# Kernel optimization log

Hardware: AMD Instinct MI355X
Metric: run time of the kernel (lower is better)

## Reference

```python
"""One layer of a hybrid decoder trunk with parallel head groups (Hymba-style).

Inputs:
  x : (BATCH, SEQ, D_MODEL) residual stream
  p : (DEPTH, BATCH, SEQ, PLE_DIM) per-layer input embeddings
  plus per-layer parameters stacked over a leading DEPTH axis.
Output: (BATCH, SEQ, D_MODEL).

Per layer:
  xn = RMSNorm(h)
  z  = xn @ W_in  -> [q | k | v | gate_attn | u_ssm | gate_ssm]
  attention heads : QK-norm, NoPE, causal LongNet mixture of dilated sliding windows
                    (128,1),(512,4),(2048,16), merged per position by softmax denominators,
                    times SiLU(gate_attn)
  S5 channel groups: 16 channels per group -> 64-dim complex diagonal state (ZOH),
                    associative scan, Re(C x) + D u, GELU + GLU, times SiLU(gate_ssm)
  h  = h + concat(attn, ssm) @ W_out
  h  = h + sigmoid(RMSNorm(h) @ W_g) * (p[i] @ W_p)
"""
import math
import jax, jax.numpy as jnp
from jax import lax

D_MODEL = 1024
BATCH = 16
SEQ = 2048
DEPTH = 1

PLE_DIM = 256
HEAD_DIM = 64
ATTN_WIDTH = D_MODEL // 2
ATTN_HEADS = ATTN_WIDTH // HEAD_DIM
SSM_WIDTH = D_MODEL - ATTN_WIDTH
SSM_GROUP = 16
SSM_GROUPS = SSM_WIDTH // SSM_GROUP
SSM_STATE = 64
MIX_WIDTH = ATTN_WIDTH + SSM_WIDTH
IN_WIDTH = 4 * ATTN_WIDTH + 2 * SSM_WIDTH
DILATED_CONFIGS = ((128, 1), (512, 4), (2048, 16))
BLOCK_Q = 128
EPS = 1e-6
DT_MIN = 1e-3
DT_MAX = 1e-1


def rms_norm(x, gain):
    xf = x.astype(jnp.float32)
    y = xf * lax.rsqrt(jnp.mean(xf * xf, axis=-1, keepdims=True) + EPS) * gain.astype(jnp.float32)
    return y.astype(x.dtype)


def banded_causal_attention(q, k, v, w):
    """q,k,v: (N, L, Dh) float32. Query i attends keys j with i-w <= j <= i.
    Returns out (N, L, Dh) and log softmax denominator (N, L)."""
    n, l, dh = q.shape
    nb = -(-l // BLOCK_Q)
    lp = nb * BLOCK_Q
    nk = BLOCK_Q + w
    qb = jnp.pad(q, ((0, 0), (0, lp - l), (0, 0))).reshape(n, nb, BLOCK_Q, dh)
    kp = jnp.pad(k, ((0, 0), (w, lp - l), (0, 0)))
    vp = jnp.pad(v, ((0, 0), (w, lp - l), (0, 0)))
    block_start = jnp.arange(nb) * BLOCK_Q
    idx = block_start[:, None] + jnp.arange(nk)[None, :]
    kb = kp[:, idx]
    vb = vp[:, idx]
    s = jnp.einsum('nbqd,nbkd->nbqk', qb, kb)
    qi = jnp.arange(BLOCK_Q)[:, None]
    kj = jnp.arange(nk)[None, :]
    key_pos = block_start[:, None, None] + kj[None] - w
    valid = (kj >= qi)[None] & (kj <= qi + w)[None] & (key_pos >= 0)
    s = jnp.where(valid[None], s, -jnp.inf)
    m = jnp.max(s, axis=-1, keepdims=True)
    e = jnp.exp(s - m)
    den = jnp.sum(e, axis=-1)
    o = jnp.einsum('nbqk,nbkd->nbqd', e, vb) / den[..., None]
    lse = m[..., 0] + jnp.log(den)
    return o.reshape(n, lp, dh)[:, :l], lse.reshape(n, lp)[:, :l]


def dilated_window_attention(q, k, v, window, dilation):
    """q,k,v: (B, S, H, Dh). Query t attends t, t-d, t-2d, ... down to t-window.
    Keys are gathered by stride: positions are split into residue classes mod d."""
    b, s, h, dh = q.shape
    l = s // dilation
    w = window // dilation

    def to_classes(t):
        return t.reshape(b, l, dilation, h, dh).transpose(0, 2, 3, 1, 4).reshape(b * dilation * h, l, dh)

    o, lse = banded_causal_attention(to_classes(q), to_classes(k), to_classes(v), w)
    o = o.reshape(b, dilation, h, l, dh).transpose(0, 3, 1, 2, 4).reshape(b, s, h, dh)
    lse = lse.reshape(b, dilation, h, l).transpose(0, 3, 1, 2).reshape(b, s, h)
    return o, lse


def dilated_mixture_attention(q, k, v, q_gain, k_gain):
    """q,k,v: (B, S, ATTN_WIDTH). QK-norm, NoPE, LongNet mixture of dilations."""
    b, s, _ = q.shape

    def heads(t):
        return t.reshape(b, s, ATTN_HEADS, HEAD_DIM).astype(jnp.float32)

    qh = rms_norm(heads(q), q_gain) * (HEAD_DIM ** -0.5)
    kh = rms_norm(heads(k), k_gain)
    vh = heads(v)
    outs, lses = [], []
    for window, dilation in DILATED_CONFIGS:
        o, lse = dilated_window_attention(qh, kh, vh, window, dilation)
        outs.append(o)
        lses.append(lse)
    wts = jax.nn.softmax(jnp.stack(lses), axis=0)
    o = jnp.sum(wts[..., None] * jnp.stack(outs), axis=0)
    return o.reshape(b, s, ATTN_WIDTH).astype(q.dtype)


def s5_glu(u, lam_re, lam_im, log_dt, b_re, b_im, c_re, c_im, d_skip, w_glu, b_glu):
    """u: (B, S, SSM_WIDTH). S5 MIMO diagonal complex SSM per group of 16 channels."""
    f32 = jnp.float32
    bsz, s, _ = u.shape
    uf = u.astype(f32)
    ug = uf.reshape(bsz, s, SSM_GROUPS, SSM_GROUP)
    lam_re = lam_re.astype(f32); lam_im = lam_im.astype(f32)
    dt = jnp.exp(log_dt.astype(f32))[:, None]
    mag = jnp.exp(lam_re * dt)
    a_re = mag * jnp.cos(lam_im * dt)
    a_im = mag * jnp.sin(lam_im * dt)
    den = lam_re * lam_re + lam_im * lam_im
    num_re = a_re - 1.0
    coef_re = (num_re * lam_re + a_im * lam_im) / den
    coef_im = (a_im * lam_re - num_re * lam_im) / den
    b_re = b_re.astype(f32); b_im = b_im.astype(f32)
    bb_re = coef_re[..., None] * b_re - coef_im[..., None] * b_im
    bb_im = coef_re[..., None] * b_im + coef_im[..., None] * b_re
    bu_re = jnp.einsum('bsgc,gnc->bsgn', ug, bb_re)
    bu_im = jnp.einsum('bsgc,gnc->bsgn', ug, bb_im)
    ar = jnp.broadcast_to(a_re, bu_re.shape)
    ai = jnp.broadcast_to(a_im, bu_re.shape)

    def combine(left, right):
        ar1, ai1, br1, bi1 = left
        ar2, ai2, br2, bi2 = right
        return (ar2 * ar1 - ai2 * ai1,
                ar2 * ai1 + ai2 * ar1,
                ar2 * br1 - ai2 * bi1 + br2,
                ar2 * bi1 + ai2 * br1 + bi2)

    _, _, xr, xi = lax.associative_scan(combine, (ar, ai, bu_re, bu_im), axis=1)
    y = (jnp.einsum('bsgn,gcn->bsgc', xr, c_re.astype(f32))
         - jnp.einsum('bsgn,gcn->bsgc', xi, c_im.astype(f32))).reshape(bsz, s, SSM_WIDTH)
    y = y + d_skip.astype(f32) * uf
    yg = jax.nn.gelu(y, approximate=False)
    out = yg * jax.nn.sigmoid(yg @ w_glu.astype(f32) + b_glu.astype(f32))
    return out.astype(u.dtype)


def setup_inputs(seed: int = 0) -> dict:
    key = jax.random.key(seed)
    ks = jax.random.split(key, 24)
    f32 = jnp.float32
    nrm = lambda k, shape, scale: jax.random.normal(k, shape, f32) * scale
    x = nrm(ks[0], (BATCH, SEQ, D_MODEL), 1.0)
    p = nrm(ks[1], (DEPTH, BATCH, SEQ, PLE_DIM), 1.0)
    mix_norm = 1.0 + nrm(ks[2], (DEPTH, D_MODEL), 0.02)
    w_in = nrm(ks[3], (DEPTH, D_MODEL, IN_WIDTH), D_MODEL ** -0.5)
    q_norm = 1.0 + nrm(ks[4], (DEPTH, HEAD_DIM), 0.02)
    k_norm = 1.0 + nrm(ks[5], (DEPTH, HEAD_DIM), 0.02)
    n_idx = jnp.arange(SSM_STATE, dtype=f32)
    lambda_re = -0.5 + nrm(ks[6], (DEPTH, SSM_GROUPS, SSM_STATE), 0.01)
    lambda_im = math.pi * n_idx + nrm(ks[7], (DEPTH, SSM_GROUPS, SSM_STATE), 0.01)
    log_dt = jax.random.uniform(ks[8], (DEPTH, SSM_GROUPS), f32, math.log(DT_MIN), math.log(DT_MAX))
    b_re = nrm(ks[9], (DEPTH, SSM_GROUPS, SSM_STATE, SSM_GROUP), (2.0 * SSM_GROUP) ** -0.5)
    b_im = nrm(ks[10], (DEPTH, SSM_GROUPS, SSM_STATE, SSM_GROUP), (2.0 * SSM_GROUP) ** -0.5)
    c_re = nrm(ks[11], (DEPTH, SSM_GROUPS, SSM_GROUP, SSM_STATE), (2.0 * SSM_STATE) ** -0.5)
    c_im = nrm(ks[12], (DEPTH, SSM_GROUPS, SSM_GROUP, SSM_STATE), (2.0 * SSM_STATE) ** -0.5)
    d_skip = nrm(ks[13], (DEPTH, SSM_WIDTH), 1.0)
    w_glu = nrm(ks[14], (DEPTH, SSM_WIDTH, SSM_WIDTH), SSM_WIDTH ** -0.5)
    b_glu = nrm(ks[15], (DEPTH, SSM_WIDTH), 0.02)
    w_out = nrm(ks[16], (DEPTH, MIX_WIDTH, D_MODEL), MIX_WIDTH ** -0.5)
    ple_norm = 1.0 + nrm(ks[17], (DEPTH, D_MODEL), 0.02)
    w_ple_gate = nrm(ks[18], (DEPTH, D_MODEL, D_MODEL), D_MODEL ** -0.5)
    w_ple_proj = nrm(ks[19], (DEPTH, PLE_DIM, D_MODEL), PLE_DIM ** -0.5)
    return {"x": x, "p": p, "mix_norm": mix_norm, "w_in": w_in, "q_norm": q_norm,
            "k_norm": k_norm, "lambda_re": lambda_re, "lambda_im": lambda_im, "log_dt": log_dt,
            "b_re": b_re, "b_im": b_im, "c_re": c_re, "c_im": c_im, "d_skip": d_skip,
            "w_glu": w_glu, "b_glu": b_glu, "w_out": w_out, "ple_norm": ple_norm,
            "w_ple_gate": w_ple_gate, "w_ple_proj": w_ple_proj}


def reference(x, p, mix_norm, w_in, q_norm, k_norm, lambda_re, lambda_im, log_dt,
              b_re, b_im, c_re, c_im, d_skip, w_glu, b_glu, w_out, ple_norm,
              w_ple_gate, w_ple_proj):
    A = ATTN_WIDTH
    splits = [A, 2 * A, 3 * A, 4 * A, 4 * A + SSM_WIDTH]
    h = x
    for i in range(DEPTH):
        xn = rms_norm(h, mix_norm[i])
        z = xn @ w_in[i]
        q, k, v, gate_a, u, gate_s = jnp.split(z, splits, axis=-1)
        attn = dilated_mixture_attention(q, k, v, q_norm[i], k_norm[i]) * jax.nn.silu(gate_a)
        ssm = s5_glu(u, lambda_re[i], lambda_im[i], log_dt[i], b_re[i], b_im[i], c_re[i],
                     c_im[i], d_skip[i], w_glu[i], b_glu[i]) * jax.nn.silu(gate_s)
        h = h + jnp.concatenate([attn, ssm], axis=-1) @ w_out[i]
        gate = jax.nn.sigmoid(rms_norm(h, ple_norm[i]) @ w_ple_gate[i])
        h = h + gate * (p[i] @ w_ple_proj[i])
    return h
```

## Files before the change

kernel.hip:

```cpp
#include <hip/hip_runtime.h>
#include <hip/hip_cooperative_groups.h>
#include <cstdio>
#include <cstdint>
namespace cg = cooperative_groups;

#ifndef N_LAUNCH
#define N_LAUNCH 1
#endif

typedef unsigned short bf16_t;
typedef short bf16x8 __attribute__((ext_vector_type(8)));
typedef float f32x4 __attribute__((ext_vector_type(4)));
typedef unsigned u32x4 __attribute__((ext_vector_type(4)));

constexpr int NB = 16, SEQ = 2048, DM = 1024, T = NB * SEQ, AW = 512, NH = 8, HD = 64, NG = 32, NS = 64, GC = 16, PLE = 256, INW = 3072;
constexpr float EPS = 1e-6f;
constexpr float QSCALE = 0.125f * 1.4426950408889634f;

constexpr size_t MiB = 1u << 20;
constexpr size_t WS_CTL = 0;
constexpr size_t WS_WINT = 1 * MiB, WS_WGLUT = 7 * MiB, WS_WOUTT = 8 * MiB, WS_WGT = 10 * MiB, WS_WPT = 12 * MiB;
constexpr size_t WS_RRMSX = 13 * MiB, WS_RRMSH = 13 * MiB + 256 * 1024;
constexpr size_t WS_DEN = 14 * MiB;
constexpr size_t WS_SSPART = 17 * MiB;
// ... 632 lines not shown

__device__ __forceinline__ XcdBarrier xcd_barrier_post(unsigned* bar, volatile LAS unsigned* st) {
    XcdBarrier b; b.bar = bar; b.x = xb_xcc_id(); b.st = st;
    if (threadIdx.x == 0) (void)xb_add(&bar[XB_XCNT(b.x)], 1u);
    return b;
}
__device__ __forceinline__ void xcd_barrier_complete(unsigned* bar, unsigned x, unsigned& nloc, unsigned& nx) {
    const unsigned G = gridDim.x * gridDim.y * gridDim.z;
    unsigned sum, cnt, mine, sp = 0u;
    for (;;) {
        sum = 0u; cnt = 0u; mine = 0u;
#pragma unroll
        for (unsigned j = 0; j < 16; ++j) { const unsigned c = xb_ld(&bar[XB_XCNT(j)]); sum += c; cnt += (c > 0u) ? 1u : 0u; mine = (j == x) ? c : mine; }
        if (sum == G) break;
        __builtin_amdgcn_s_sleep(1);
        if ((++sp & 255u) == 0u) { if (xb_ld(&bar[XB_TMO])) break; if (sp > XB_SPIN_CAP) { atomicAdd(&bar[XB_TMO], 1u); break; } }
    }
    nloc = mine > 0u ? mine : 1u; nx = cnt > 0u ? cnt : 1u;
}

__device__ __forceinline__ void xcd_barrier(const XcdBarrier& b) {
    asm volatile("s_waitcnt vmcnt(0)" ::: "memory");
    wg_sync();
    if (threadIdx.x == 0) {
        unsigned* bar = b.bar;
        __builtin_amdgcn_s_waitcnt(0);
        unsigned nloc = b.st[0], nx = b.st[1];
        if (nloc == 0u) { xcd_barrier_complete(bar, b.x, nloc, nx); b.st[0] = nloc; b.st[1] = nx; }
        const unsigned old = xb_add(&bar[XB_XSUB(b.x)], 1u);
        const unsigned gen = old / nloc;
        if (old + 1u == (gen + 1u) * nloc) {
            __builtin_amdgcn_fence(__ATOMIC_RELEASE, "agent");
            asm volatile("s_waitcnt vmcnt(0)" ::: "memory");
            const unsigned og = xb_add(&bar[XB_TOP], 1u);
            const unsigned tg = og / nx;
            if (og + 1u == (tg + 1u) * nx) xb_add(&bar[XB_TOPGEN], 1u);
            else XB_SPIN(xb_ld(&bar[XB_TOPGEN]) == tg, bar);
            __builtin_amdgcn_fence(__ATOMIC_ACQUIRE, "agent");
            xb_add(&bar[XB_XGEN(b.x)], 1u);
            asm volatile("s_waitcnt vmcnt(0)" ::: "memory");
        } else {
            XB_SPIN(xb_ld(&bar[XB_XGEN(b.x)]) == gen, bar);
            __builtin_amdgcn_fence(__ATOMIC_ACQUIRE, "agent");
            asm volatile("s_waitcnt vmcnt(0)" ::: "memory");
        }
    }
    wg_sync();
}

__device__ __forceinline__ void xcd_arrive(const XcdBarrier& b) {
    asm volatile("s_waitcnt vmcnt(0)" ::: "memory");
    wg_sync();
    if (threadIdx.x == 0) {
        unsigned* bar = b.bar;
        __builtin_amdgcn_s_waitcnt(0);
        unsigned nloc = b.st[0], nx = b.st[1];
        if (nloc == 0u) { xcd_barrier_complete(bar, b.x, nloc, nx); b.st[0] = nloc; b.st[1] = nx; }
        const unsigned old = xb_add(&bar[XB_XSUB(b.x)], 1u);
        const unsigned gen = old / nloc;
        if (old + 1u == (gen + 1u) * nloc) {
            __builtin_amdgcn_fence(__ATOMIC_RELEASE, "agent");
            asm volatile("s_waitcnt vmcnt(0)" ::: "memory");
            const unsigned og = xb_add(&bar[XB_TOP], 1u);
            const unsigned tg = og / nx;
            if (og + 1u == (tg + 1u) * nx) xb_add(&bar[XB_TOPGEN], 1u);
            xb_add(&bar[XB_XGEN(b.x)], 1u);
        }
        b.st[2] = gen;
    }
}
__device__ __forceinline__ void xcd_wait(const XcdBarrier& b) {
    if (threadIdx.x == 0) {
        unsigned* bar = b.bar; const unsigned gen = b.st[2];
        XB_SPIN(xb_ld(&bar[XB_TOPGEN]) == gen, bar);
        __builtin_amdgcn_fence(__ATOMIC_ACQUIRE, "agent");
        asm volatile("s_waitcnt vmcnt(0)" ::: "memory");
    }
    wg_sync();
}

__device__ __forceinline__ void xcd_wait_wave(unsigned* bar, volatile LAS unsigned* st, int lane) {
    if (lane == 0) { const unsigned gen = st[2]; XB_SPIN(xb_ld(&bar[XB_TOPGEN]) == gen, bar); }
    __builtin_amdgcn_fence(__ATOMIC_ACQUIRE, "agent");
    asm volatile("s_waitcnt vmcnt(0)" ::: "memory");
}
typedef float f32x16 __attribute__((ext_vector_type(16)));
namespace ssm {
constexpr int SLOT = 52224, OFF_BU = 0, OFF_X = 32768, OFF_U = 49152;
typedef float f32x2v __attribute__((ext_vector_type(2)));
__device__ __forceinline__ f32x2v gelu2(f32x2v v) {
    f32x2v av; av.x = fabsf(v.x); av.y = fabsf(v.y);
    const f32x2v d = av * 0.2316418882f + 1.0f;
    f32x2v t; t.x = __builtin_amdgcn_rcpf(d.x); t.y = __builtin_amdgcn_rcpf(d.y);
    f32x2v q = t * 0.5307027145f + (-0.7265760135f); q = q * t + 0.7107068705f; q = q * t + (-0.142248368f); q = q * t + 0.127414796f; q = q * t;
    const f32x2v s = (av * av) * (-0.72134752044f);
    f32x2v e; e.x = __builtin_amdgcn_exp2f(s.x); e.y = __builtin_amdgcn_exp2f(s.y);
    const f32x2v m = av * (q * e);
    f32x2v r; r.x = fmaxf(v.x, 0.f); r.y = fmaxf(v.y, 0.f);
    return r - m;
}
__device__ __forceinline__ void pair(const Params& P, int itA, int itB, LAS unsigned char* lds, const bool hidden) {
    const float* lam_re = P.in[6]; const float* lam_im = P.in[7]; const float* log_dt = P.in[8];
    const float* b_re = P.in[9]; const float* b_im = P.in[10]; const float* c_re = P.in[11]; const float* c_im = P.in[12]; const float* d_skip = P.in[13];
    const bf16_t* U = (const bf16_t*)(P.ws + WS_U); bf16_t* YG = (bf16_t*)(P.ws + WS_YG);
    const int tid = threadIdx.x, lane = tid & 63, c32 = lane & 31, hh = lane >> 5, i16 = lane & 15, g4 = lane >> 4;
    const int w = __builtin_amdgcn_readfirstlane(tid >> 6);
    const int slot = w < 4 ? (w & 1) : ((w >> 1) & 1);
    const int role = w < 2 ? 1 : (w < 4 ? 0 : 2 + (w & 1));
    const int it = slot ? itB : itA;
    const bool live = it < NB * NG;
    const int b = live ? it / NG : 0, g = live ? it % NG : 0;
    LAS unsigned char* sb = lds + slot * SLOT;
    const bf16_t* ub = U + (size_t)(b * NG + g) * SEQ * GC;
    float ar = 0.f, ai = 0.f; bf16x8 bfr[2][2]; bf16x8 cfr[4]; f32x4 dsk = (f32x4){0.f, 0.f, 0.f, 0.f};
#pragma unroll
    for (int q = 0; q < 2; ++q) { bfr[q][0] = (bf16x8){0, 0, 0, 0, 0, 0, 0, 0}; bfr[q][1] = bfr[q][0]; }
#pragma unroll
    for (int ks = 0; ks < 4; ++ks) cfr[ks] = (bf16x8){0, 0, 0, 0, 0, 0, 0, 0};
    if (role < 2) {
        const float dt = expf(log_dt[g]);
#pragma unroll
        for (int q = 0; q < 2; ++q) {
            const int n = 32 * q + c32;
            const float lr = lam_re[g * NS + n], li = lam_im[g * NS + n];
            const float mag = expf(lr * dt); float sn, cs; sincosf(li * dt, &sn, &cs);
            const float a_r = mag * cs, a_i = mag * sn;
            const float dn = lr * lr + li * li, nr = a_r - 1.f;
            const float cr = (nr * lr + a_i * li) / dn, ci = (a_i * lr - nr * li) / dn;
            if (q == hh) { ar = a_r; ai = a_i; }
            const f32x4* brp = (const f32x4*)(b_re + (size_t)(g * NS + n) * GC + 8 * hh); const f32x4* bip = (const f32x4*)(b_im + (size_t)(g * NS + n) * GC + 8 * hh);
            const f32x4 br0 = brp[0], br1 = brp[1], bi0 = bip[0], bi1 = bip[1];
            const f32x4 re0 = br0 * cr - bi0 * ci, re1 = br1 * cr - bi1 * ci, im0 = bi0 * cr + br0 * ci, im1 = bi1 * cr + br1 * ci;
            u32x4 wre, wim;
            wre.x = cvtpk(re0[0], re0[1]); wre.y = cvtpk(re0[2], re0[3]); wre.z = cvtpk(re1[0], re1[1]); wre.w = cvtpk(re1[2], re1[3]);
            wim.x = cvtpk(im0[0], im0[1]); wim.y = cvtpk(im0[2], im0[3]); wim.z = cvtpk(im1[0], im1[1]); wim.w = cvtpk(im1[2], im1[3]);
            bfr[q][0] = __builtin_bit_cast(bf16x8, wre); bfr[q][1] = __builtin_bit_cast(bf16x8, wim);
        }
    } else {
#pragma unroll
        for (int ks = 0; ks < 4; ++ks) {
            const int n0 = 16 * ks + 4 * g4;
            const f32x4 cre = *(const f32x4*)(c_re + (size_t)(g * GC + i16) * NS + n0), cim = *(const f32x4*)(c_im + (size_t)(g * GC + i16) * NS + n0);
            u32x4 wc; wc.x = cvtpk(cre[0], -cim[0]); wc.y = cvtpk(cre[1], -cim[1]); wc.z = cvtpk(cre[2], -cim[2]); wc.w = cvtpk(cre[3], -cim[3]);
            cfr[ks] = __builtin_bit_cast(bf16x8, wc);
        }
        dsk = *(const f32x4*)(d_skip + g * GC + 4 * g4);
    }
    float xr = 0.f, xi = 0.f;
    const float a2r = ar * ar - ai * ai, a2i = 2.f * ar * ai;
    constexpr int NT = SEQ / 32;
#define SSM_BAR() do { asm volatile("s_waitcnt lgkmcnt(0)" ::: "memory"); __builtin_amdgcn_s_barrier(); asm volatile("" ::: "memory"); } while (0)
    if (role == 0) {
        const bf16_t* up = ub + c32 * GC + 8 * hh;
        bf16x8 aA = __builtin_nontemporal_load((const bf16x8*)up), aB = __builtin_nontemporal_load((const bf16x8*)(up + 32 * GC));
#define SSM_PRODUCE(step_, a_) do { \
            LAS unsigned char* wb = sb + OFF_BU + ((step_) & 1) * 16384; \
            *(LAS bf16x8*)(sb + OFF_U + ((step_) % 3) * 1024 + c32 * 32 + hh * 16) = (a_);     \
            _Pragma("unroll") for (int q = 0; q < 2; ++q) { \
                f32x16 z = {0.f, 0.f, 0.f, 0.f, 0.f, 0.f, 0.f, 0.f, 0.f, 0.f, 0.f, 0.f, 0.f, 0.f, 0.f, 0.f}; \
                const f32x16 dre = __builtin_amdgcn_mfma_f32_32x32x16_bf16((a_), bfr[q][0], z, 0, 0, 0); \
                const f32x16 dim = __builtin_amdgcn_mfma_f32_32x32x16_bf16((a_), bfr[q][1], z, 0, 0, 0); \
                _Pragma("unroll") for (int r = 0; r < 16; ++r) { const int tau = (r & 3) + 8 * (r >> 2) + 4 * hh; \
                    *(LAS float*)(wb + (tau >> 1) * 1024 + 16 * (32 * q + c32) + 8 * (tau & 1)) = dre[r]; *(LAS float*)(wb + (tau >> 1) * 1024 + 16 * (32 * q + c32) + 8 * (tau & 1) + 4) = dim[r]; } \
            } } while (0)
        for (int step = 0; step < NT; step += 2) {
            SSM_PRODUCE(step, aA);
            aA = __builtin_nontemporal_load((const bf16x8*)(up + (size_t)(step + 2 < NT ? step + 2 : NT - 1) * 32 * GC));
            SSM_BAR();
            SSM_PRODUCE(step + 1, aB);
            aB = __builtin_nontemporal_load((const bf16x8*)(up + (size_t)(step + 3 < NT ? step + 3 : NT - 1) * 32 * GC));
            SSM_BAR();
        }
        SSM_BAR(); SSM_BAR();
#undef SSM_PRODUCE
    } else if (role == 1) {
        unsigned xoff[2][16];
#pragma unroll
        for (int p = 0; p < 2; ++p)
#pragma unroll
            for (int k = 0; k < 16; ++k) xoff[p][k] = (unsigned)(OFF_X + p * 8192 + k * 256 + 16 * ((lane >> 2) ^ k) + 4 * (lane & 3));
#define SSM_SCAN(par_) do { \
            LAS const unsigned char* rb = sb + OFF_BU + (par_) * 16384 + 16 * lane; \
            f32x4 b2[16]; \
            _Pragma("unroll") for (int j = 0; j < 16; ++j) b2[j] = *(LAS const f32x4*)(rb + j * 1024);     \
            _Pragma("unroll") for (int j = 0; j < 16; ++j) { \
                { const float nr = fmaf(ar, xr, fmaf(-ai, xi, b2[j][0])); xi = fmaf(ar, xi, fmaf(ai, xr, b2[j][1])); xr = nr; } \
                *(LAS unsigned*)(sb + xoff[par_][(2 * j) & 15] + ((2 * j) >> 4) * 4096) = cvtpk(xr, xi); \
                { const float nr = fmaf(ar, xr, fmaf(-ai, xi, b2[j][2])); xi = fmaf(ar, xi, fmaf(ai, xr, b2[j][3])); xr = nr; } \
                *(LAS unsigned*)(sb + xoff[par_][(2 * j + 1) & 15] + ((2 * j + 1) >> 4) * 4096) = cvtpk(xr, xi); \
            } } while (0)
        SSM_BAR();
        for (int step = 1; step <= NT; step += 2) {
            SSM_SCAN(0); SSM_BAR();
            SSM_SCAN(1); SSM_BAR();
        }
        SSM_BAR();
#undef SSM_SCAN
    } else {
#define SSM_CONSUME(step_) do { \
            const int tile = (step_) - 2, tau = 16 * (role - 2) + i16, tok = tile * 32 + tau; \
            LAS const unsigned char* xb = sb + OFF_X + (tile & 1) * 8192; \
            const unsigned long long uw = *(LAS const unsigned long long*)(sb + OFF_U + (tile % 3) * 1024 + tau * 32 + g4 * 8); \
            f32x4 acc = (f32x4){0.f, 0.f, 0.f, 0.f}; \
            _Pragma("unroll") for (int ks = 0; ks < 4; ++ks) { \
                const bf16x8 xf = *(LAS const bf16x8*)(xb + tau * 256 + 16 * ((4 * ks + g4) ^ (tau & 15))); \
                acc = __builtin_amdgcn_mfma_f32_16x16x32_bf16(cfr[ks], xf, acc, 0, 0, 0); } \
            const unsigned u0 = (unsigned)uw, u1 = (unsigned)(uw >> 32); \
            const f32x2v ya = gelu2((f32x2v){acc[0] + dsk[0] * bflo(u0), acc[1] + dsk[1] * bfhi(u0)}), yb = gelu2((f32x2v){acc[2] + dsk[2] * bflo(u1), acc[3] + dsk[3] * bfhi(u1)}); \
            const float y0 = ya.x, y1 = ya.y, y2 = yb.x, y3 = yb.y; \
            if (live) *(unsigned long long*)(YG + ((size_t)b * SEQ + tok) * AW + g * GC + 4 * g4) = (unsigned long long)cvtpk(y0, y1) | ((unsigned long long)cvtpk(y2, y3) << 32); \
        } while (0)
        if (hidden) {
            const bf16_t* NUM = (const bf16_t*)(P.ws + WS_NUM); const float* DEN = (const float*)(P.ws + WS_DEN); const bf16_t* GA = (const bf16_t*)(P.ws + WS_GA);
            bf16_t* MIX = (bf16_t*)(P.ws + WS_MIX); const f32x4* pin = (const f32x4*)P.in[1]; unsigned long long* PB8 = (unsigned long long*)(P.ws + WS_PB);
            const size_t hbase = ((size_t)blockIdx.x * 4 + (w - 4)) * 64 + lane, hstride = (size_t)gridDim.x * 256;
            u32x4 mn0[2], mn1[2], mn2[2], mga[2]; float md0[2], md1[2], md2[2]; f32x4 pv;
#define H_ISSUE_M(k_, B_) do { const size_t i_ = hbase + (size_t)(k_) * hstride; const int row_ = (int)(i_ >> 6), c8_ = (int)(i_ & 63) * 8, h_ = c8_ >> 6; \
                md0[B_] = DEN[(size_t)row_ * NH + h_]; md1[B_] = DEN[((size_t)T + row_) * NH + h_]; md2[B_] = DEN[((size_t)2 * T + row_) * NH + h_]; \
                mn0[B_] = *(const u32x4*)(NUM + (size_t)row_ * AW + c8_); mn1[B_] = *(const u32x4*)(NUM + ((size_t)T + row_) * AW + c8_); mn2[B_] = *(const u32x4*)(NUM + ((size_t)2 * T + row_) * AW + c8_); \
                mga[B_] = __builtin_nontemporal_load((const u32x4*)(GA + (size_t)row_ * AW + c8_)); } while (0)
#define H_FINISH_M(k_, B_) do { const size_t i_ = hbase + (size_t)(k_) * hstride; const int row_ = (int)(i_ >> 6), c8_ = (int)(i_ & 63) * 8; \
                const float inv_ = __builtin_amdgcn_rcpf(md0[B_] + md1[B_] + md2[B_]); u32x4 o_; \
                _Pragma("unroll") for (int j = 0; j < 4; ++j) { const float lo_ = (bflo(mn0[B_][j]) + bflo(mn1[B_][j]) + bflo(mn2[B_][j])) * inv_ * bflo(mga[B_][j]); \
                    const float hi_ = (bfhi(mn0[B_][j]) + bfhi(mn1[B_][j]) + bfhi(mn2[B_][j])) * inv_ * bfhi(mga[B_][j]); o_[j] = cvtpk(lo_, hi_); } \
                *(u32x4*)(MIX + (size_t)row_ * DM + c8_) = o_; } while (0)
#define H_ISSUE_P(k_) do { pv = __builtin_nontemporal_load(pin + hbase + (size_t)(k_) * hstride); } while (0)
#define H_FINISH_P(k_) do { __builtin_nontemporal_store((unsigned long long)cvtpk(pv.x, pv.y) | ((unsigned long long)cvtpk(pv.z, pv.w) << 32), PB8 + hbase + (size_t)(k_) * hstride); } while (0)
            SSM_BAR();
            H_ISSUE_P(0); SSM_BAR();
            SSM_CONSUME(2); SSM_BAR();
            H_FINISH_P(0); H_ISSUE_P(1); SSM_CONSUME(3); SSM_BAR();
            SSM_CONSUME(4); SSM_BAR();
            H_FINISH_P(1); H_ISSUE_P(2); SSM_CONSUME(5); SSM_BAR();
            SSM_CONSUME(6); SSM_BAR();
            H_FINISH_P(2); H_ISSUE_P(3); SSM_CONSUME(7); SSM_BAR();
            xcd_wait_wave((unsigned*)(P.ws + WS_CTL), (volatile LAS unsigned*)(lds + LDSCTL_OFF), lane);
            for (int m = 4; m < 32; m += 2) {
                if (m - 4 < MERGE_HIDDEN) H_ISSUE_M(m - 4, 0);
                SSM_CONSUME(2 * m); SSM_BAR();
                if (m > 4 && m - 5 < MERGE_HIDDEN) H_FINISH_M(m - 5, 1);
                H_FINISH_P(m - 1); H_ISSUE_P(m); SSM_CONSUME(2 * m + 1); SSM_BAR();
                if (m - 3 < MERGE_HIDDEN) H_ISSUE_M(m - 3, 1);
                SSM_CONSUME(2 * m + 2); SSM_BAR();
                if (m - 4 < MERGE_HIDDEN) H_FINISH_M(m - 4, 0);
                H_FINISH_P(m); H_ISSUE_P(m + 1); SSM_CONSUME(2 * m + 3); SSM_BAR();
            }
            SSM_CONSUME(64); SSM_BAR();
            if (27 < MERGE_HIDDEN) H_FINISH_M(27, 1);
            H_FINISH_P(31); SSM_CONSUME(65); SSM_BAR();
#undef H_ISSUE_M
#undef H_FINISH_M
#undef H_ISSUE_P
#undef H_FINISH_P
        } else {
            SSM_BAR(); SSM_BAR();
            for (int step = 2; step < NT + 2; ++step) { SSM_CONSUME(step); SSM_BAR(); }
        }
#undef SSM_CONSUME
    }
#undef SSM_BAR
    wg_sync();
}
}
__device__ __forceinline__ void ph_ssm(const Params& P, LAS unsigned char* lds, const bool hidden) {
    for (int pr = (int)blockIdx.x; 2 * pr < NB * NG; pr += (int)gridDim.x) ssm::pair(P, 2 * pr, 2 * pr + 1, lds, hidden);
}
__device__ __forceinline__ void ph_merge(const Params& P, const Ctx& c) {
    unsigned char* ws = P.ws;
    const bf16_t* NUM = (const bf16_t*)(ws + WS_NUM); const float* DEN = (const float*)(ws + WS_DEN); const bf16_t* GA = (const bf16_t*)(ws + WS_GA); bf16_t* MIX = (bf16_t*)(ws + WS_MIX);
    for (size_t i = c.gtid; i < (size_t)T * 64; i += c.nthr) {
        const int row = (int)(i >> 6), c8 = (int)(i & 63) * 8, h = c8 >> 6;
        const float den = DEN[(size_t)row * NH + h] + DEN[((size_t)T + row) * NH + h] + DEN[((size_t)2 * T + row) * NH + h];
        const float inv = 1.0f / den;
        const u32x4 n0 = *(const u32x4*)(NUM + (size_t)row * AW + c8), n1 = *(const u32x4*)(NUM + ((size_t)T + row) * AW + c8), n2 = *(const u32x4*)(NUM + ((size_t)2 * T + row) * AW + c8);
        const u32x4 ga = *(const u32x4*)(GA + (size_t)row * AW + c8);
        u32x4 o;
#pragma unroll
        for (int j = 0; j < 4; ++j) { const float lo = (bflo(n0[j]) + bflo(n1[j]) + bflo(n2[j])) * inv * bflo(ga[j]); const float hi = (bfhi(n0[j]) + bfhi(n1[j]) + bfhi(n2[j])) * inv * bfhi(ga[j]); o[j] = pk2(lo, hi); }
        *(u32x4*)(MIX + (size_t)row * DM + c8) = o;
    }
}
__device__ __forceinline__ void ph_merge_rest(const Params& P) {
    unsigned char* ws = P.ws;
    const bf16_t* NUM = (const bf16_t*)(ws + WS_NUM); const float* DEN = (const float*)(ws + WS_DEN); const bf16_t* GA = (const bf16_t*)(ws + WS_GA); bf16_t* MIX = (bf16_t*)(ws + WS_MIX);
    const int w = (int)threadIdx.x >> 6, lane = (int)threadIdx.x & 63;
    const size_t hbase = ((size_t)blockIdx.x * 4 + (w & 3)) * 64 + lane, hstride = (size_t)gridDim.x * 256;
#pragma unroll 4
    for (int k = MERGE_HIDDEN + (w >> 2); k < 32; k += 2) {
        const size_t i = hbase + (size_t)k * hstride; const int row = (int)(i >> 6), c8 = (int)(i & 63) * 8, h = c8 >> 6;
        const float den = DEN[(size_t)row * NH + h] + DEN[((size_t)T + row) * NH + h] + DEN[((size_t)2 * T + row) * NH + h];
        const float inv = __builtin_amdgcn_rcpf(den);
        const u32x4 n0 = *(const u32x4*)(NUM + (size_t)row * AW + c8), n1 = *(const u32x4*)(NUM + ((size_t)T + row) * AW + c8), n2 = *(const u32x4*)(NUM + ((size_t)2 * T + row) * AW + c8);
        const u32x4 ga = __builtin_nontemporal_load((const u32x4*)(GA + (size_t)row * AW + c8));
        u32x4 o;
#pragma unroll
        for (int j = 0; j < 4; ++j) { const float lo = (bflo(n0[j]) + bflo(n1[j]) + bflo(n2[j])) * inv * bflo(ga[j]); const float hi = (bfhi(n0[j]) + bfhi(n1[j]) + bfhi(n2[j])) * inv * bfhi(ga[j]); o[j] = cvtpk(lo, hi); }
        *(u32x4*)(MIX + (size_t)row * DM + c8) = o;
    }
}
constexpr int XCNT_WORD0 = 3456 + 64;
struct InOrder : pg8::StaticOrder {
    const float* x; bf16_t* XB; float* rr; unsigned* cnt; int stag, slot, row0, lane;
    __device__ __forceinline__ void a_ready(const pg8::Unit& u) const {
        if (stag && (u.pm & 15) >= 8 && u.pn < 4) {
            if (threadIdx.x < 64) {
                unsigned sp = 0u;
                while ((unsigned)__builtin_amdgcn_readfirstlane(__hip_atomic_load(cnt, __ATOMIC_RELAXED, __HIP_MEMORY_SCOPE_AGENT)) < 256u) { __builtin_amdgcn_s_sleep(2); if (++sp > (1u << 20)) break; }
                __builtin_amdgcn_fence(__ATOMIC_ACQUIRE, "agent");
                asm volatile("s_waitcnt vmcnt(0)" ::: "memory");
            }
            asm volatile("" ::: "memory"); __builtin_amdgcn_s_barrier(); asm volatile("" ::: "memory");
        }
    }
    __device__ __forceinline__ void done(const pg8::Unit& u) const {
        if (stag && (u.pm & 15) < 8 && (u.pn >> 2) == slot) {
            convert_rows_wt(x, XB, rr, row0, lane);
            if (lane == 0) __hip_atomic_fetch_add(cnt, 1u, __ATOMIC_RELAXED, __HIP_MEMORY_SCOPE_AGENT);
        }
    }
};
__device__ __forceinline__ void ph_inproj(const Params& P, LAS unsigned char* lds) {
    unsigned char* ws = P.ws;
    pg8::Gemm g{(const bf16_t*)(ws + WS_XB), (const bf16_t*)(ws + WS_WINT), T, INW, DM}; InOrder S; S.init(T, INW, (int)gridDim.x, (int)blockIdx.x);
    const int c = (int)blockIdx.x, lbl = c & 7, w = (int)threadIdx.x >> 6;
    S.x = P.in[0]; S.XB = (bf16_t*)(ws + WS_XB); S.rr = (float*)(ws + WS_RRMSX); S.cnt = (unsigned*)(ws + WS_CTL) + XCNT_WORD0 + 64 * lbl;
    S.stag = gridDim.x == 256; S.slot = (c >> 3) & 1; S.lane = (int)threadIdx.x & 63;
    S.row0 = (16 * lbl + 8) * 256 + ((c >> 3) * 8 + w) * 8;
    pg8::EpiInProj E{(const float*)(ws + WS_RRMSX), P.in[4], P.in[5], (bf16_t*)(ws + WS_Q), (bf16_t*)(ws + WS_K), (bf16_t*)(ws + WS_V), (bf16_t*)(ws + WS_GA), (bf16_t*)(ws + WS_GS), (bf16_t*)(ws + WS_U)};
    pg8::gemm_phase<pg8::EpiInProj, InOrder, true, true>(lds, g, S, E);
}
__device__ __forceinline__ void ph_glu(const Params& P, LAS unsigned char* lds) {
    unsigned char* ws = P.ws;
    pg8::Gemm g{(const bf16_t*)(ws + WS_YG), (const bf16_t*)(ws + WS_WGLUT), T, AW, AW}; pg8::StaticOrder S; S.init(T, AW, (int)gridDim.x, (int)blockIdx.x);
    pg8::EpiGlu E{P.in[15], (const bf16_t*)(ws + WS_YG), (const bf16_t*)(ws + WS_GS), (bf16_t*)(ws + WS_MIX)};
    pg8::gemm_phase<pg8::EpiGlu, pg8::StaticOrder, true, true>(lds, g, S, E);
}
__device__ __forceinline__ void gemm_out(const Params& P, LAS unsigned char* lds) {
    unsigned char* ws = P.ws;
    pg8::Gemm g{(const bf16_t*)(ws + WS_MIX), (const bf16_t*)(ws + WS_WOUTT), T, DM, DM}; pg8::StaticOrder S; S.init(T, DM, (int)gridDim.x, (int)blockIdx.x);
    pg8::EpiOut E{(const bf16_t*)(ws + WS_XB), (bf16_t*)(ws + WS_HB), (float*)(ws + WS_SSPART)};
    pg8::gemm_phase<pg8::EpiOut, pg8::StaticOrder, true, true>(lds, g, S, E);
}
struct SubOrder {
    pg8::StaticOrder S; int first, count;
    __device__ __forceinline__ bool next(int i, pg8::Unit& u) const { return i < count && S.next(first + i, u); }
    __device__ __forceinline__ void a_ready(const pg8::Unit&) const {}
    __device__ __forceinline__ void done(const pg8::Unit&) const {}
};
__device__ __forceinline__ void gemm_proj(const Params& P, LAS unsigned char* lds, int first, int count) {
    unsigned char* ws = P.ws;
    pg8::Gemm g{(const bf16_t*)(ws + WS_PB), (const bf16_t*)(ws + WS_WPT), T, DM, PLE}; SubOrder S; S.S.init(T, DM, (int)gridDim.x, (int)blockIdx.x); S.first = first; S.count = count;
    pg8::EpiProj E{(bf16_t*)(ws + WS_PROJ)};
    pg8::gemm_phase<pg8::EpiProj, SubOrder, true, true>(lds, g, S, E);
}
__device__ __forceinline__ void ph_outproj(const Params& P, LAS unsigned char* lds) {
    gemm_out(P, lds);
}
__device__ __forceinline__ void ph_gate(const Params& P, LAS unsigned char* lds) {
    unsigned char* ws = P.ws;
    pg8::Gemm g{(const bf16_t*)(ws + WS_HB), (const bf16_t*)(ws + WS_WGT), T, DM, DM}; pg8::StaticOrder S; S.init(T, DM, (int)gridDim.x, (int)blockIdx.x);
    { float* RRH = (float*)(ws + WS_RRMSH); const float* SSP = (const float*)(ws + WS_SSPART); pg8::Unit u;
      for (int i = 0; S.next(i, u); ++i)
          for (int rr = (int)threadIdx.x; rr < 256; rr += 512) { const int r = u.pm * 256 + rr; const f32x4* sp = (const f32x4*)(SSP + (size_t)r * 16); const f32x4 t4 = (sp[0] + sp[1]) + (sp[2] + sp[3]);
              RRH[r] = __builtin_amdgcn_rsqf(((t4[0] + t4[1]) + (t4[2] + t4[3])) * (1.f / DM) + EPS); }
      wg_sync(); }
    pg8::EpiGate E{(const float*)(ws + WS_RRMSH), (const bf16_t*)(ws + WS_PROJ), (const bf16_t*)(ws + WS_HB), P.out};
    pg8::gemm_phase<pg8::EpiGate, pg8::StaticOrder, true, true>(lds, g, S, E);
}

constexpr int NPHASE = 6;
__global__ void __launch_bounds__(512, 2) mega(Params P) {
    extern __shared__ __attribute__((aligned(16))) unsigned char lds_raw[];
    LAS unsigned char* lds = (LAS unsigned char*)lds_raw;
    Ctx c; c.lane = threadIdx.x & 63; c.gtid = blockIdx.x * 512 + threadIdx.x; c.nthr = gridDim.x * 512; c.gwave = c.gtid >> 6; c.nwaves = c.nthr >> 6;
    cg::grid_group grid = cg::this_grid();
    volatile LAS unsigned* xbst = (volatile LAS unsigned*)(lds + LDSCTL_OFF);
    if (threadIdx.x < 4) xbst[threadIdx.x] = 0u;
    wg_sync();
    XcdBarrier xbar = xcd_barrier_post((unsigned*)(P.ws + WS_CTL), xbst);
    const int lo = P.ph_lo, hi = P.ph_hi;
#define IN(k) (lo <= (k) && (k) < hi)
#define SEAM(k) do { if (IN(k) && IN((k) + 1)) { if (P.use_cg) grid.sync(); else xcd_barrier(xbar); } } while (0)
#ifndef REP
#define REP -1
#endif
#define RUN(k, body) do { if (IN(k)) { body; if (REP == (k)) { wg_sync(); body; } } } while (0)
#define ARRIVE(k) do { if (IN(k) && IN((k) + 1) && !P.use_cg) xcd_arrive(xbar); } while (0)
#define WAIT(k) do { if (IN(k) && IN((k) + 1)) { if (P.use_cg) grid.sync(); else xcd_wait(xbar); } } while (0)
    RUN(0, ph_prep(P, c, lds));
    ARRIVE(0);
    if (IN(1)) { ph_prep_late(P, c, lds, 0); wg_sync(); }
    WAIT(0);
    RUN(1, ph_inproj(P, lds));
    ARRIVE(1);
    if (IN(2)) { ph_prep_late(P, c, lds, 1); wg_sync(); }
    WAIT(1);
    const bool hid = (gridDim.x == 256) && IN(2) && IN(3);
    if (IN(2)) {
        ph_attn(P, lds);
        if (hid) xcd_arrive(xbar); else ph_prep_p(P, c);
        ph_ssm(P, lds, hid);
    }
    ARRIVE(2);
    if (hid) ph_merge_rest(P);
    WAIT(2);
    if (IN(3)) { if (hid) ph_glu(P, lds); else if (blockIdx.x & 1) { ph_glu(P, lds); ph_merge(P, c); } else { ph_merge(P, c); ph_glu(P, lds); } }
    ARRIVE(3);
    if (IN(4)) gemm_proj(P, lds, 0, 1);
    WAIT(3);
    RUN(4, ph_outproj(P, lds));
    ARRIVE(4);
    if (IN(4)) gemm_proj(P, lds, 1, 1 << 20);
    WAIT(4);
    if (IN(5)) ph_gate(P, lds);
    if (REP == 45) { xcd_barrier(xbar); ph_outproj(P, lds); xcd_barrier(xbar); ph_gate(P, lds); }
#undef IN
#undef SEAM
}

extern "C" void kernel_launch(void* const* d_in, const int* in_sizes, int n_in, void* d_out, int out_size, void* d_ws, size_t ws_size, hipStream_t stream) {
    static int grid = 0;
    if (grid == 0) {
        int dev = 0, cus = 0, per_cu = 0;
        (void)hipGetDevice(&dev); (void)hipDeviceGetAttribute(&cus, hipDeviceAttributeMultiprocessorCount, dev);
        if (hipFuncSetAttribute((const void*)mega, hipFuncAttributeMaxDynamicSharedMemorySize, LDS_BYTES) != hipSuccess) fprintf(stderr, "kernel_launch: hipFuncSetAttribute failed\n");
        (void)hipOccupancyMaxActiveBlocksPerMultiprocessor(&per_cu, (const void*)mega, 512, LDS_BYTES);
        if (per_cu < 1) { fprintf(stderr, "kernel_launch: occupancy query says %d blocks per CU\n", per_cu); per_cu = 1; }
        grid = cus;
        if (n_in != 20 || ws_size < WS_END) { fprintf(stderr, "kernel_launch: unexpected n_in %d / ws %zu\n", n_in, ws_size); }
    }
    (void)hipMemsetAsync((char*)d_ws + WS_CTL, 0, (XCD_BAR_WORDS + 64 + 8 * 64) * 4, stream);
    Params p{};
    for (int i = 0; i < 20; ++i) p.in[i] = (const float*)d_in[i];
    p.out = (float*)d_out; p.ws = (unsigned char*)d_ws;
#if N_LAUNCH == 1
    p.ph_lo = 0; p.ph_hi = NPHASE;
    void* args[] = {&p};
    hipError_t e = hipLaunchCooperativeKernel((const void*)mega, dim3(grid), dim3(512), args, LDS_BYTES, stream);
    if (e != hipSuccess) fprintf(stderr, "cooperative launch failed: %s (grid %d)\n", hipGetErrorString(e), grid);
#else
    for (int ph = 0; ph < NPHASE; ++ph) { p.ph_lo = ph; p.ph_hi = ph + 1; hipLaunchKernelGGL(mega, dim3(grid), dim3(512), LDS_BYTES, stream, p); }
#endif
}
```

Before: 594.3 us.

## Deepen SSM input prefetch, vectorize LDS stores, prioritize scan wave, drop host memset

The SSM producer wave now keeps eight input tiles in flight instead of two, and writes the MFMA results to LDS as packed 16-byte stores. The scan wave runs at raised priority so it is not starved. The hidden merge/PLE work moves onto two waves, each handling two streams, which frees waves 4-5. The host-side memset of the barrier control words is replaced by an in-kernel zeroing by block 0 plus a magic-flag handshake, removing a separate launch. In exchange there is more register pressure, and the spin-wait relies on a flag that the kernel clears at exit.

```diff
diff --git a/kernel.hip b/kernel.hip
--- a/kernel.hip
+++ b/kernel.hip
@@ -808,7 +808,10 @@
 #define SSM_BAR() do { asm volatile("s_waitcnt lgkmcnt(0)" ::: "memory"); __builtin_amdgcn_s_barrier(); asm volatile("" ::: "memory"); } while (0)
     if (role == 0) {
         const bf16_t* up = ub + c32 * GC + 8 * hh;
-        bf16x8 aA = __builtin_nontemporal_load((const bf16x8*)up), aB = __builtin_nontemporal_load((const bf16x8*)(up + 32 * GC));
+        constexpr int PF = 8;
+        bf16x8 ua[PF];
+#pragma unroll
+        for (int i = 0; i < PF; ++i) ua[i] = __builtin_nontemporal_load((const bf16x8*)(up + (size_t)i * 32 * GC));
 #define SSM_PRODUCE(step_, a_) do { \
             LAS unsigned char* wb = sb + OFF_BU + ((step_) & 1) * 16384; \
             *(LAS bf16x8*)(sb + OFF_U + ((step_) % 3) * 1024 + c32 * 32 + hh * 16) = (a_);     \
@@ -816,16 +819,16 @@
                 f32x16 z = {0.f, 0.f, 0.f, 0.f, 0.f, 0.f, 0.f, 0.f, 0.f, 0.f, 0.f, 0.f, 0.f, 0.f, 0.f, 0.f}; \
                 const f32x16 dre = __builtin_amdgcn_mfma_f32_32x32x16_bf16((a_), bfr[q][0], z, 0, 0, 0); \
                 const f32x16 dim = __builtin_amdgcn_mfma_f32_32x32x16_bf16((a_), bfr[q][1], z, 0, 0, 0); \
-                _Pragma("unroll") for (int r = 0; r < 16; ++r) { const int tau = (r & 3) + 8 * (r >> 2) + 4 * hh; \
-                    *(LAS float*)(wb + (tau >> 1) * 1024 + 16 * (32 * q + c32) + 8 * (tau & 1)) = dre[r]; *(LAS float*)(wb + (tau >> 1) * 1024 + 16 * (32 * q + c32) + 8 * (tau & 1) + 4) = dim[r]; } \
+                _Pragma("unroll") for (int r = 0; r < 16; r += 2) { const int tau = (r & 3) + 8 * (r >> 2) + 4 * hh;     \
+                    *(LAS f32x4*)(wb + (tau >> 1) * 1024 + 16 * (32 * q + c32)) = (f32x4){dre[r], dim[r], dre[r + 1], dim[r + 1]}; } \
             } } while (0)
-        for (int step = 0; step < NT; step += 2) {
-            SSM_PRODUCE(step, aA);
-            aA = __builtin_nontemporal_load((const bf16x8*)(up + (size_t)(step + 2 < NT ? step + 2 : NT - 1) * 32 * GC));
-            SSM_BAR();
-            SSM_PRODUCE(step + 1, aB);
-            aB = __builtin_nontemporal_load((const bf16x8*)(up + (size_t)(step + 3 < NT ? step + 3 : NT - 1) * 32 * GC));
-            SSM_BAR();
+        for (int step = 0; step < NT; step += PF) {
+#pragma unroll
+            for (int i = 0; i < PF; ++i) {
+                SSM_PRODUCE(step + i, ua[i]);
+                ua[i] = __builtin_nontemporal_load((const bf16x8*)(up + (size_t)(step + i + PF < NT ? step + i + PF : NT - 1) * 32 * GC));
+                SSM_BAR();
+            }
         }
         SSM_BAR(); SSM_BAR();
 #undef SSM_PRODUCE
@@ -845,12 +848,14 @@
                 { const float nr = fmaf(ar, xr, fmaf(-ai, xi, b2[j][2])); xi = fmaf(ar, xi, fmaf(ai, xr, b2[j][3])); xr = nr; } \
                 *(LAS unsigned*)(sb + xoff[par_][(2 * j + 1) & 15] + ((2 * j + 1) >> 4) * 4096) = cvtpk(xr, xi); \
             } } while (0)
+        __builtin_amdgcn_s_setprio(3);
         SSM_BAR();
         for (int step = 1; step <= NT; step += 2) {
             SSM_SCAN(0); SSM_BAR();
             SSM_SCAN(1); SSM_BAR();
         }
         SSM_BAR();
+        __builtin_amdgcn_s_setprio(0);
 #undef SSM_SCAN
     } else {
 #define SSM_CONSUME(step_) do { \
@@ -866,48 +871,47 @@
             const float y0 = ya.x, y1 = ya.y, y2 = yb.x, y3 = yb.y; \
             if (live) *(unsigned long long*)(YG + ((size_t)b * SEQ + tok) * AW + g * GC + 4 * g4) = (unsigned long long)cvtpk(y0, y1) | ((unsigned long long)cvtpk(y2, y3) << 32); \
         } while (0)
-        if (hidden) {
+        if (hidden && w >= 6) {
             const bf16_t* NUM = (const bf16_t*)(P.ws + WS_NUM); const float* DEN = (const float*)(P.ws + WS_DEN); const bf16_t* GA = (const bf16_t*)(P.ws + WS_GA);
-            bf16_t* MIX = (bf16_t*)(P.ws + WS_MIX); const f32x4* pin = (const f32x4*)P.in[1]; unsigned long long* PB8 = (unsigned long long*)(P.ws + WS_PB);
-            const size_t hbase = ((size_t)blockIdx.x * 4 + (w - 4)) * 64 + lane, hstride = (size_t)gridDim.x * 256;
-            u32x4 mn0[2], mn1[2], mn2[2], mga[2]; float md0[2], md1[2], md2[2]; f32x4 pv;
-#define H_ISSUE_M(k_, B_) do { const size_t i_ = hbase + (size_t)(k_) * hstride; const int row_ = (int)(i_ >> 6), c8_ = (int)(i_ & 63) * 8, h_ = c8_ >> 6; \
-                md0[B_] = DEN[(size_t)row_ * NH + h_]; md1[B_] = DEN[((size_t)T + row_) * NH + h_]; md2[B_] = DEN[((size_t)2 * T + row_) * NH + h_]; \
-                mn0[B_] = *(const u32x4*)(NUM + (size_t)row_ * AW + c8_); mn1[B_] = *(const u32x4*)(NUM + ((size_t)T + row_) * AW + c8_); mn2[B_] = *(const u32x4*)(NUM + ((size_t)2 * T + row_) * AW + c8_); \
-                mga[B_] = __builtin_nontemporal_load((const u32x4*)(GA + (size_t)row_ * AW + c8_)); } while (0)
-#define H_FINISH_M(k_, B_) do { const size_t i_ = hbase + (size_t)(k_) * hstride; const int row_ = (int)(i_ >> 6), c8_ = (int)(i_ & 63) * 8; \
-                const float inv_ = __builtin_amdgcn_rcpf(md0[B_] + md1[B_] + md2[B_]); u32x4 o_; \
-                _Pragma("unroll") for (int j = 0; j < 4; ++j) { const float lo_ = (bflo(mn0[B_][j]) + bflo(mn1[B_][j]) + bflo(mn2[B_][j])) * inv_ * bflo(mga[B_][j]); \
-                    const float hi_ = (bfhi(mn0[B_][j]) + bfhi(mn1[B_][j]) + bfhi(mn2[B_][j])) * inv_ * bfhi(mga[B_][j]); o_[j] = cvtpk(lo_, hi_); } \
+            bf16_t* MIX = (bf16_t*)(P.ws + WS_MIX);
+            const size_t hb0 = ((size_t)blockIdx.x * 4 + 2 * (w - 6)) * 64 + lane, hb1 = hb0 + 64, hstride = (size_t)gridDim.x * 256;
+            u32x4 mn0[2][2], mn1[2][2], mn2[2][2], mga[2][2]; float md0[2][2], md1[2][2], md2[2][2];
+            const f32x4* pin = (const f32x4*)P.in[1]; unsigned long long* PB8 = (unsigned long long*)(P.ws + WS_PB); f32x4 pvv[2];
+#define HP_STEP(par_, j_, fin_, iss_) do { \
+                if (fin_) { const size_t o_ = ((par_) ? hb1 : hb0) + (size_t)((j_) - 1) * hstride; __builtin_nontemporal_store((unsigned long long)cvtpk(pvv[par_].x, pvv[par_].y) | ((unsigned long long)cvtpk(pvv[par_].z, pvv[par_].w) << 32), PB8 + o_); } \
+                if (iss_) pvv[par_] = __builtin_nontemporal_load(pin + ((par_) ? hb1 : hb0) + (size_t)(j_) * hstride); } while (0)
+#define H_ISSUE_1(S_, k_, B_) do { const size_t i_ = ((S_) ? hb1 : hb0) + (size_t)(k_) * hstride; const int row_ = (int)(i_ >> 6), c8_ = (int)(i_ & 63) * 8, h_ = c8_ >> 6; \
+                md0[S_][B_] = DEN[(size_t)row_ * NH + h_]; md1[S_][B_] = DEN[((size_t)T + row_) * NH + h_]; md2[S_][B_] = DEN[((size_t)2 * T + row_) * NH + h_]; \
+                mn0[S_][B_] = *(const u32x4*)(NUM + (size_t)row_ * AW + c8_); mn1[S_][B_] = *(const u32x4*)(NUM + ((size_t)T + row_) * AW + c8_); mn2[S_][B_] = *(const u32x4*)(NUM + ((size_t)2 * T + row_) * AW + c8_); \
+                mga[S_][B_] = __builtin_nontemporal_load((const u32x4*)(GA + (size_t)row_ * AW + c8_)); } while (0)
+#define H_FINISH_1(S_, k_, B_) do { const size_t i_ = ((S_) ? hb1 : hb0) + (size_t)(k_) * hstride; const int row_ = (int)(i_ >> 6), c8_ = (int)(i_ & 63) * 8; \
+                const float inv_ = __builtin_amdgcn_rcpf(md0[S_][B_] + md1[S_][B_] + md2[S_][B_]); u32x4 o_; \
+                _Pragma("unroll") for (int j = 0; j < 4; ++j) { const float lo_ = (bflo(mn0[S_][B_][j]) + bflo(mn1[S_][B_][j]) + bflo(mn2[S_][B_][j])) * inv_ * bflo(mga[S_][B_][j]); \
+                    const float hi_ = (bfhi(mn0[S_][B_][j]) + bfhi(mn1[S_][B_][j]) + bfhi(mn2[S_][B_][j])) * inv_ * bfhi(mga[S_][B_][j]); o_[j] = cvtpk(lo_, hi_); } \
                 *(u32x4*)(MIX + (size_t)row_ * DM + c8_) = o_; } while (0)
-#define H_ISSUE_P(k_) do { pv = __builtin_nontemporal_load(pin + hbase + (size_t)(k_) * hstride); } while (0)
-#define H_FINISH_P(k_) do { __builtin_nontemporal_store((unsigned long long)cvtpk(pv.x, pv.y) | ((unsigned long long)cvtpk(pv.z, pv.w) << 32), PB8 + hbase + (size_t)(k_) * hstride); } while (0)
-            SSM_BAR();
-            H_ISSUE_P(0); SSM_BAR();
-            SSM_CONSUME(2); SSM_BAR();
-            H_FINISH_P(0); H_ISSUE_P(1); SSM_CONSUME(3); SSM_BAR();
-            SSM_CONSUME(4); SSM_BAR();
-            H_FINISH_P(1); H_ISSUE_P(2); SSM_CONSUME(5); SSM_BAR();
-            SSM_CONSUME(6); SSM_BAR();
-            H_FINISH_P(2); H_ISSUE_P(3); SSM_CONSUME(7); SSM_BAR();
+#define H_ISSUE_M(k_, B_) do { H_ISSUE_1(0, k_, B_); H_ISSUE_1(1, k_, B_); } while (0)
+#define H_FINISH_M(k_, B_) do { H_FINISH_1(0, k_, B_); H_FINISH_1(1, k_, B_); } while (0)
+            HP_STEP(0, 0, false, true); SSM_BAR(); HP_STEP(1, 0, false, true); SSM_BAR();
+            for (int j = 1; j < 4; ++j) { HP_STEP(0, j, true, true); SSM_CONSUME(2 * j); SSM_BAR(); HP_STEP(1, j, true, true); SSM_CONSUME(2 * j + 1); SSM_BAR(); }
             xcd_wait_wave((unsigned*)(P.ws + WS_CTL), (volatile LAS unsigned*)(lds + LDSCTL_OFF), lane);
             for (int m = 4; m < 32; m += 2) {
                 if (m - 4 < MERGE_HIDDEN) H_ISSUE_M(m - 4, 0);
-                SSM_CONSUME(2 * m); SSM_BAR();
+                HP_STEP(0, m, true, true); SSM_CONSUME(2 * m); SSM_BAR();
                 if (m > 4 && m - 5 < MERGE_HIDDEN) H_FINISH_M(m - 5, 1);
-                H_FINISH_P(m - 1); H_ISSUE_P(m); SSM_CONSUME(2 * m + 1); SSM_BAR();
+                HP_STEP(1, m, true, true); SSM_CONSUME(2 * m + 1); SSM_BAR();
                 if (m - 3 < MERGE_HIDDEN) H_ISSUE_M(m - 3, 1);
-                SSM_CONSUME(2 * m + 2); SSM_BAR();
+                HP_STEP(0, m + 1, true, true); SSM_CONSUME(2 * m + 2); SSM_BAR();
                 if (m - 4 < MERGE_HIDDEN) H_FINISH_M(m - 4, 0);
-                H_FINISH_P(m); H_ISSUE_P(m + 1); SSM_CONSUME(2 * m + 3); SSM_BAR();
+                HP_STEP(1, m + 1, true, true); SSM_CONSUME(2 * m + 3); SSM_BAR();
             }
-            SSM_CONSUME(64); SSM_BAR();
+            HP_STEP(0, 32, true, false); SSM_CONSUME(64); SSM_BAR();
             if (27 < MERGE_HIDDEN) H_FINISH_M(27, 1);
-            H_FINISH_P(31); SSM_CONSUME(65); SSM_BAR();
+            HP_STEP(1, 32, true, false); SSM_CONSUME(65); SSM_BAR();
+#undef HP_STEP
+#undef H_ISSUE_1
+#undef H_FINISH_1
 #undef H_ISSUE_M
 #undef H_FINISH_M
-#undef H_ISSUE_P
-#undef H_FINISH_P
         } else {
             SSM_BAR(); SSM_BAR();
             for (int step = 2; step < NT + 2; ++step) { SSM_CONSUME(step); SSM_BAR(); }
@@ -1024,6 +1028,7 @@
     pg8::gemm_phase<pg8::EpiGate, pg8::StaticOrder, true, true>(lds, g, S, E);
 }
 
+constexpr int CTL_INIT_WORDS = XCD_BAR_WORDS + 64 + 8 * 64, CTL_FLAG_WORD = CTL_INIT_WORDS + 64; constexpr unsigned CTL_MAGIC = 0x13572468u;
 constexpr int NPHASE = 6;
 __global__ void __launch_bounds__(512, 2) mega(Params P) {
     extern __shared__ __attribute__((aligned(16))) unsigned char lds_raw[];
@@ -1033,6 +1038,19 @@
     volatile LAS unsigned* xbst = (volatile LAS unsigned*)(lds + LDSCTL_OFF);
     if (threadIdx.x < 4) xbst[threadIdx.x] = 0u;
     wg_sync();
+    { unsigned* ctl = (unsigned*)(P.ws + WS_CTL);
+      if (blockIdx.x == 0) {
+          for (int i = (int)threadIdx.x; i < CTL_INIT_WORDS; i += 512) __hip_atomic_store(ctl + i, 0u, __ATOMIC_RELAXED, __HIP_MEMORY_SCOPE_AGENT);
+          asm volatile("s_waitcnt vmcnt(0)" ::: "memory");
+          wg_sync();
+          if (threadIdx.x == 0) { __builtin_amdgcn_fence(__ATOMIC_RELEASE, "agent"); asm volatile("s_waitcnt vmcnt(0)" ::: "memory"); __hip_atomic_store(ctl + CTL_FLAG_WORD, CTL_MAGIC, __ATOMIC_RELAXED, __HIP_MEMORY_SCOPE_AGENT); }
+      }
+      if (threadIdx.x == 0) {
+          unsigned sp = 0u;
+          while (__hip_atomic_load(ctl + CTL_FLAG_WORD, __ATOMIC_RELAXED, __HIP_MEMORY_SCOPE_AGENT) != CTL_MAGIC) { __builtin_amdgcn_s_sleep(1); if (++sp > (1u << 22)) break; }
+          __builtin_amdgcn_fence(__ATOMIC_ACQUIRE, "agent");
+      }
+      wg_sync(); }
     XcdBarrier xbar = xcd_barrier_post((unsigned*)(P.ws + WS_CTL), xbst);
     const int lo = P.ph_lo, hi = P.ph_hi;
 #define IN(k) (lo <= (k) && (k) < hi)
@@ -1069,6 +1087,7 @@
     if (IN(4)) gemm_proj(P, lds, 1, 1 << 20);
     WAIT(4);
     if (IN(5)) ph_gate(P, lds);
+    if (blockIdx.x == 0 && threadIdx.x == 0) __hip_atomic_store((unsigned*)(P.ws + WS_CTL) + CTL_FLAG_WORD, 0u, __ATOMIC_RELAXED, __HIP_MEMORY_SCOPE_AGENT);
     if (REP == 45) { xcd_barrier(xbar); ph_outproj(P, lds); xcd_barrier(xbar); ph_gate(P, lds); }
 #undef IN
 #undef SEAM
@@ -1085,7 +1104,6 @@
         grid = cus;
         if (n_in != 20 || ws_size < WS_END) { fprintf(stderr, "kernel_launch: unexpected n_in %d / ws %zu\n", n_in, ws_size); }
     }
-    (void)hipMemsetAsync((char*)d_ws + WS_CTL, 0, (XCD_BAR_WORDS + 64 + 8 * 64) * 4, stream);
     Params p{};
     for (int i = 0; i < 20; ++i) p.in[i] = (const float*)d_in[i];
     p.out = (float*)d_out; p.ws = (unsigned char*)d_ws;
```

Result: no change. 586.3 us (median of 2 runs) (-1.3%).
